# Kernel tuning notes

Hardware: AMD Instinct MI355X
Metric: run time of the kernel (lower is better)

## Reference

```python
"""Hybrid YOCO-style decoder trunk: causal multi-scale pooling layers, then dilated sliding-window attention layers over one shared K/V.

Inputs:
  x (BATCH, SEQ, D_MODEL) float32 residual stream; c (BATCH, D_MODEL) float32 per-sequence conditioning vector.
  Learned parameters are listed in setup_inputs().
Output:
  (BATCH, SEQ, D_MODEL) float32, the final-RMSNormed residual stream after DEPTH layers.

Layers 0..DEPTH//2-1 use the multi-scale pooling mixer. After the last of them (including its channel mixer) one
K/V set for all dilation branches is projected from the residual stream. Every later layer attends to that K/V with
its own query and output projections. Every layer ends with a gated FFN that has a causal depthwise convolution.
Every sub-layer uses RMSNorm pre-normalisation with adaLN shift/scale from c and an adaLN gate on the residual add.
"""
import math
import jax, jax.numpy as jnp
from jax import lax
import numpy as np

D_MODEL = 1024
BATCH = 8
SEQ = 4096
DEPTH = 4

N_POOL_LAYERS = DEPTH // 2
N_ATTN_LAYERS = DEPTH - N_POOL_LAYERS
POOL_WINDOWS = (2, 4, 8, 16)
N_POOL_GROUPS = len(POOL_WINDOWS)
POOL_GROUP_DIM = D_MODEL // N_POOL_GROUPS
BRANCHES = ((128, 1), (512, 4), (2048, 16))
N_BRANCHES = len(BRANCHES)
HEAD_DIM = 64
N_HEADS = D_MODEL // HEAD_DIM
D_ATTN = N_HEADS * HEAD_DIM
ATTN_BLOCK = 128
D_FF = 2816
CONV_WIDTH = 3
EPS = 1e-6
ADA_SCALE = 0.5


def _rmsnorm(x, g):
    x32 = x.astype(jnp.float32)
    y = x32 * lax.rsqrt(jnp.mean(x32 * x32, axis=-1, keepdims=True) + EPS)
    return (y * g.astype(jnp.float32)).astype(x.dtype)


def _modulate(h, shift, scale):
    return h * (1 + scale[:, None, :]) + shift[:, None, :]


def _alibi_slopes(n):
    """Standard ALiBi geometric slopes for n heads, sorted from steepest to shallowest."""
    def pow2(m):
        start = 2.0 ** (-(2.0 ** -(math.log2(m) - 3)))
        return [start ** (i + 1) for i in range(m)]
    if math.log2(n).is_integer():
        s = pow2(n)
    else:
        c = 2 ** math.floor(math.log2(n))
        s = pow2(c) + pow2(2 * c)[0::2][: n - c]
    s = np.asarray(s, dtype=np.float32)
    return -np.sort(-s)


def _pool_mixer(h, w_in, w_grp, scale, w_out):
    """Causal multi-scale pooling: per channel group, trailing mean over w positions minus the token itself."""
    b, s, _ = h.shape
    u = (h @ w_in).reshape(b, s, N_POOL_GROUPS, POOL_GROUP_DIM)
    u32 = u.astype(jnp.float32)
    csum = jnp.cumsum(u32, axis=1)
    t = jnp.arange(s)
    outs = []
    for g, w in enumerate(POOL_WINDOWS):
        cs = csum[:, :, g]
        lag = jnp.pad(cs, ((0, 0), (w, 0), (0, 0)))[:, :s]
        count = jnp.minimum(t + 1, w).astype(jnp.float32)[None, :, None]
        pooled = (cs - lag) / count - u32[:, :, g]
        outs.append(jnp.einsum('bsc,cd->bsd', pooled.astype(h.dtype), w_grp[g]))
    y = jnp.concatenate(outs, axis=-1) * scale
    return y @ w_out


def _causal_dwconv(a, w, bias):
    """Causal depthwise convolution over positions. a: (B, S, F); w: (CONV_WIDTH, F); bias: (F,)."""
    s = a.shape[1]
    ap = jnp.pad(a, ((0, 0), (CONV_WIDTH - 1, 0), (0, 0)))
    y = bias
    for k in range(CONV_WIDTH):
        y = y + ap[:, k:k + s] * w[k]
    return y


def _conv_ffn(h, w_up, conv_w, conv_b, w_down):
    a, v = jnp.split(h @ w_up, 2, axis=-1)
    a = _causal_dwconv(a, conv_w, conv_b)
    return (jax.nn.silu(a) * v) @ w_down


def _dilated_branch(q, k, v, window, dilation, slopes):
    """One dilation branch with causal ALiBi attention.

    Each query at position t attends to keys t, t-d, t-2d, ... , t-window.
    Keys are gathered by stride, splitting positions into d residue classes, and each strided
    subsequence gets a banded causal window of window//d steps, evaluated in blocks of ATTN_BLOCK
    queries against the previous and current key blocks.
    q, k, v: (B, S, H, hd); slopes: (H,). Returns out (B, S, H, hd) and log-denominator (B, S, H).
    """
    b, s, h, dh = q.shape
    n_steps = window // dilation
    blk = max(ATTN_BLOCK, n_steps)
    sub_len = s // dilation
    nb = -(-sub_len // blk)
    sub_pad = nb * blk

    def to_sub(t):
        t = t.reshape(b, sub_len, dilation, h, dh).transpose(0, 2, 1, 3, 4).reshape(b * dilation, sub_len, h, dh)
        return jnp.pad(t, ((0, 0), (0, sub_pad - sub_len), (0, 0), (0, 0)))

    def with_prev(t):
        tb = t.reshape(-1, nb, blk, h, dh)
        prev = jnp.pad(tb, ((0, 0), (1, 0), (0, 0), (0, 0), (0, 0)))[:, :nb]
        return jnp.concatenate([prev, tb], axis=2)

    qb = to_sub(q).reshape(-1, nb, blk, h, dh)
    kb = with_prev(to_sub(k))
    vb = with_prev(to_sub(v))

    scores = jnp.einsum('bnqhd,bnkhd->bnhqk', qb, kb).astype(jnp.float32) * (dh ** -0.5)
    qi = jnp.arange(blk)[:, None] + blk
    ki = jnp.arange(2 * blk)[None, :]
    delta = qi - ki
    key_idx = jnp.arange(nb)[:, None] * blk + jnp.arange(2 * blk)[None, :] - blk
    valid = ((delta >= 0) & (delta <= n_steps))[None] & (key_idx >= 0)[:, None, :]
    bias = -slopes[:, None, None] * (delta * dilation).astype(jnp.float32)[None]
    scores = jnp.where(valid[None, :, None], scores + bias[None, None], -jnp.inf)
    lse = jax.nn.logsumexp(scores, axis=-1)
    p = jnp.exp(scores - lse[..., None])
    out = jnp.einsum('bnhqk,bnkhd->bnqhd', p.astype(v.dtype), vb)

    out = out.reshape(b, dilation, sub_pad, h, dh)[:, :, :sub_len]
    out = out.transpose(0, 2, 1, 3, 4).reshape(b, s, h, dh)
    lse = lse.transpose(0, 1, 3, 2).reshape(b, dilation, sub_pad, h)[:, :, :sub_len]
    lse = lse.transpose(0, 2, 1, 3).reshape(b, s, h)
    return out, lse


def _dilated_attention(h, kv, w_q, w_o, slopes):
    """Mixture of dilations: per head slot, branch outputs weighted by their softmax denominators.

    h: (B, S, D); kv: (B, S, 2, N_BRANCHES, H, hd) shared; slopes: (N_BRANCHES, H).
    """
    b, s, _ = h.shape
    q = (h @ w_q).reshape(b, s, N_BRANCHES, N_HEADS, HEAD_DIM)
    outs, lses = [], []
    for g, (window, dil) in enumerate(BRANCHES):
        o, l = _dilated_branch(q[:, :, g], kv[:, :, 0, g], kv[:, :, 1, g], window, dil, slopes[g])
        outs.append(o)
        lses.append(l)
    wts = jax.nn.softmax(jnp.stack(lses, axis=0), axis=0)
    o = jnp.sum(wts[..., None] * jnp.stack(outs, axis=0).astype(jnp.float32), axis=0)
    return o.reshape(b, s, D_ATTN).astype(h.dtype) @ w_o


def setup_inputs(seed: int = 0) -> dict:
    key = jax.random.key(seed)
    ks = jax.random.split(key, 24)

    def nrm(k, shape, scale):
        return jax.random.normal(k, shape, jnp.float32) * scale

    D, F, G = D_MODEL, D_FF, N_BRANCHES
    return {
        "x": nrm(ks[0], (BATCH, SEQ, D), 1.0),
        "c": nrm(ks[1], (BATCH, D), 1.0),
        "ada_w": nrm(ks[2], (DEPTH, D, 6 * D), ADA_SCALE * D ** -0.5),
        "ada_b": nrm(ks[3], (DEPTH, 6 * D), 0.02),
        "norm1_g": 1.0 + nrm(ks[4], (DEPTH, D), 0.05),
        "norm2_g": 1.0 + nrm(ks[5], (DEPTH, D), 0.05),
        "pool_w_in": nrm(ks[6], (N_POOL_LAYERS, D, D), D ** -0.5),
        "pool_w_grp": nrm(ks[7], (N_POOL_LAYERS, N_POOL_GROUPS, POOL_GROUP_DIM, POOL_GROUP_DIM), POOL_GROUP_DIM ** -0.5),
        "pool_scale": 1.0 + nrm(ks[8], (N_POOL_LAYERS, D), 0.1),
        "pool_w_out": nrm(ks[9], (N_POOL_LAYERS, D, D), D ** -0.5),
        "kv_norm_g": 1.0 + nrm(ks[10], (D,), 0.05),
        "kv_ada_w": nrm(ks[11], (D, 2 * D), ADA_SCALE * D ** -0.5),
        "kv_ada_b": nrm(ks[12], (2 * D,), 0.02),
        "w_kv": nrm(ks[13], (D, 2 * G * D_ATTN), D ** -0.5),
        "attn_w_q": nrm(ks[14], (N_ATTN_LAYERS, D, G * D_ATTN), D ** -0.5),
        "attn_w_o": nrm(ks[15], (N_ATTN_LAYERS, D_ATTN, D), D_ATTN ** -0.5),
        "ffn_w_up": nrm(ks[16], (DEPTH, D, 2 * F), D ** -0.5),
        "ffn_conv_w": nrm(ks[17], (DEPTH, CONV_WIDTH, F), CONV_WIDTH ** -0.5),
        "ffn_conv_b": nrm(ks[18], (DEPTH, F), 0.02),
        "ffn_w_down": nrm(ks[19], (DEPTH, F, D), F ** -0.5),
        "final_g": 1.0 + nrm(ks[20], (D,), 0.05),
    }


def reference(x, c, ada_w, ada_b, norm1_g, norm2_g, pool_w_in, pool_w_grp, pool_scale, pool_w_out,
              kv_norm_g, kv_ada_w, kv_ada_b, w_kv, attn_w_q, attn_w_o,
              ffn_w_up, ffn_conv_w, ffn_conv_b, ffn_w_down, final_g):
    b, s, _ = x.shape
    cond = jax.nn.silu(c)
    slopes = jnp.asarray(_alibi_slopes(N_BRANCHES * N_HEADS)).reshape(N_BRANCHES, N_HEADS)
    kv = None
    for layer in range(DEPTH):
        mod = cond @ ada_w[layer] + ada_b[layer]
        sh1, sc1, g1, sh2, sc2, g2 = jnp.split(mod, 6, axis=-1)
        h = _modulate(_rmsnorm(x, norm1_g[layer]), sh1, sc1)
        if layer < N_POOL_LAYERS:
            y = _pool_mixer(h, pool_w_in[layer], pool_w_grp[layer], pool_scale[layer], pool_w_out[layer])
        else:
            if layer == N_POOL_LAYERS:
                kv_shift, kv_scale = jnp.split(cond @ kv_ada_w + kv_ada_b, 2, axis=-1)
                hkv = _modulate(_rmsnorm(x, kv_norm_g), kv_shift, kv_scale)
                kv = (hkv @ w_kv).reshape(b, s, 2, N_BRANCHES, N_HEADS, HEAD_DIM)
            j = layer - N_POOL_LAYERS
            y = _dilated_attention(h, kv, attn_w_q[j], attn_w_o[j], slopes)
        x = x + g1[:, None, :] * y
        h = _modulate(_rmsnorm(x, norm2_g[layer]), sh2, sc2)
        x = x + g2[:, None, :] * _conv_ffn(h, ffn_w_up[layer], ffn_conv_w[layer], ffn_conv_b[layer], ffn_w_down[layer])
    return _rmsnorm(x, final_g)
```

## Files before the change

kernel.hip:

```cpp
#include <hip/hip_runtime.h>
#include <hip/hip_cooperative_groups.h>
#include <cstdio>
#include <cstdint>
#include <cmath>
namespace cg = cooperative_groups;

#define LAS __attribute__((address_space(3)))
typedef unsigned short bf16_t;
typedef short bf16x8 __attribute__((ext_vector_type(8)));
typedef short s16x4 __attribute__((ext_vector_type(4)));
typedef float f32x4 __attribute__((ext_vector_type(4)));
typedef float f32x16 __attribute__((ext_vector_type(16)));
typedef unsigned u32x4 __attribute__((ext_vector_type(4)));
typedef unsigned u32x2 __attribute__((ext_vector_type(2)));

constexpr int SEQ = 4096, DM = 1024, NB = 8, MTOT = NB * SEQ, FF = 2816, NUP = 2 * FF, DEPTH = 4;
constexpr int MC = 16384;
constexpr float EPS = 1e-6f;
constexpr float LOG2E = 1.4426950408889634f;
constexpr int NTHREADS = 512, NWAVES = 8;
constexpr int LDS_BYTES = 147456;

constexpr size_t MiB = 1u << 20;
constexpr size_t WS_MOD = 0;
constexpr size_t WS_KVMOD = 4 * 8 * 6144 * 4;
constexpr size_t WS_BAR = 896 * 1024;
constexpr size_t WA_WIN = 1 * MiB;
constexpr size_t WA_WGRP = 5 * MiB;
constexpr size_t WA_WOUT = 6 * MiB;
constexpr size_t WA_WUP = 10 * MiB;
constexpr size_t WA_WDN = 32 * MiB;
constexpr size_t WA_H = 44 * MiB;
constexpr size_t WA_AV = 108 * MiB;
constexpr size_t WA_U = 108 * MiB, WA_PB = 172 * MiB, WA_Y = 236 * MiB;
constexpr size_t WB_WKV = 1 * MiB;
constexpr size_t WB_WQ = 13 * MiB;
constexpr size_t WB_WO = 25 * MiB;
constexpr size_t WB_WUP = 29 * MiB;
constexpr size_t WB_WDN = 51 * MiB;
constexpr size_t WB_H = 62 * MiB;
constexpr size_t WB_LSE = 94 * MiB;
constexpr size_t WB_KV = 97 * MiB;
constexpr size_t WB_Q = 289 * MiB;
constexpr size_t WB_AV = 289 * MiB;
constexpr size_t WB_H2 = 480 * MiB;
constexpr size_t WS_XTAIL = 128 * MiB;
constexpr size_t WS_HALO = 470 * MiB;
constexpr size_t WS_RAW0 = 474 * MiB;

__device__ __forceinline__ unsigned f2bf(float f) { unsigned u = __builtin_bit_cast(unsigned, f); return (u + 0x7fffu + ((u >> 16) & 1u)) >> 16; }
__device__ __forceinline__ unsigned cvt_pk_bf16(float lo, float hi) { unsigned r; asm volatile("v_cvt_pk_bf16_f32 %0, %1, %2" : "=v"(r) : "v"(lo), "v"(hi)); return r; }
__device__ __forceinline__ unsigned pk2(float lo, float hi) { unsigned r; asm("v_cvt_pk_bf16_f32 %0, %1, %2" : "=v"(r) : "v"(lo), "v"(hi)); return r; }
__device__ __forceinline__ float bflo(unsigned w) { return __builtin_bit_cast(float, w << 16); }
__device__ __forceinline__ float bfhi(unsigned w) { return __builtin_bit_cast(float, w & 0xffff0000u); }
__device__ __forceinline__ float wave_sum(float v) {
#pragma unroll
    for (int o = 1; o < 64; o <<= 1) v += __shfl_xor(v, o);
    return v;
}
#define LDS_WAIT() asm volatile("s_waitcnt lgkmcnt(0)" ::: "memory")

namespace pg8 {
constexpr int BM = 256, BK = 64, HALF = 128, HTB = HALF * BK * 2, STAGE_BYTES = 8 * HTB, NXCD = 8, WGM = 8;
__host__ __device__ __forceinline__ int lds_byte(int r, int c) { const int st = (r >> 4) * 2 + (c >> 5), rr = r & 15, cc = c & 31, ob = rr * 64 + cc * 2; return st * 1024 + (ob ^ (((ob >> 9) & 1) << 5)); }
__host__ __device__ __forceinline__ void stage_rc(int b, int& R, int& C) { const int st = b / 1024, sb = b % 1024, swz = sb ^ (((sb >> 9) & 1) << 5); R = (st >> 1) * 16 + swz / 64; C = (st & 1) * 32 + (swz % 64) / 2; }
__host__ __device__ __forceinline__ int perm32(int rho) { const int n = rho >> 4, i = rho & 15; return 8 * (i >> 2) + 4 * n + (i & 3); }

struct Unit { int pm, pn; };
struct Gemm { const bf16_t* A; const bf16_t* Bt; int M, N, K, lda, ldb, a_pn_koff; };

struct StaticOrder {
    int nM, nN, nwg, G, c;
    __device__ void init(int M, int N, int G_, int c_) { nM = M / BM; nN = N / BM; nwg = nM * nN; G = G_; c = c_; }
    __device__ bool next(int i, Unit& u) const {
        const long L = (long)i * G + c; if (L >= nwg) return false;
        int wgid = (int)L; { const int q = nwg / NXCD, r = nwg % NXCD, xcd = wgid % NXCD, off = wgid / NXCD; wgid = (xcd < r ? xcd * (q + 1) : r * (q + 1) + (xcd - r) * q) + off; }
        const int nig = WGM * nN, gid = wgid / nig, fm = gid * WGM, gsz = (nM - fm) < WGM ? (nM - fm) : WGM;
        u.pm = fm + ((wgid % nig) % gsz); u.pn = (wgid % nig) / gsz; return true;
    }
};

struct EpiBf16 {
    static constexpr bool PERM = true;
    bf16_t* O; int ldc; const float* cscale;
    __device__ __forceinline__ void operator()(const f32x4 (&acc)[2][2][4][2], const Unit& u, int wr, int wc, int fr, int fq) const {
        const int row0 = u.pm * BM + wr * 64 + fr; const int col0 = u.pn * BM + wc * 32 + 8 * fq;
        f32x4 sv[2][2];
#pragma unroll
        for (int bj = 0; bj < 2; ++bj)
#pragma unroll
            for (int n = 0; n < 2; ++n) sv[bj][n] = cscale ? *(const f32x4*)(cscale + col0 + bj * HALF + 4 * n) : (f32x4){1.f, 1.f, 1.f, 1.f};
#pragma unroll
        for (int ai = 0; ai < 2; ++ai)
#pragma unroll
            for (int m = 0; m < 4; ++m) { bf16_t* rowp = O + (size_t)(row0 + ai * HALF + m * 16) * ldc + col0;
#pragma unroll
                for (int bj = 0; bj < 2; ++bj) { const f32x4 v0 = acc[ai][bj][m][0] * sv[bj][0], v1 = acc[ai][bj][m][1] * sv[bj][1];
                    u32x4 w; w.x = cvt_pk_bf16(v0[0], v0[1]); w.y = cvt_pk_bf16(v0[2], v0[3]); w.z = cvt_pk_bf16(v1[0], v1[1]); w.w = cvt_pk_bf16(v1[2], v1[3]);
                    *(u32x4*)(rowp + bj * HALF) = w; } }
    }
};
struct EpiQKV {
    static constexpr bool PERM = true;
    bf16_t* O; size_t mat_stride; float scale;
    __device__ __forceinline__ void operator()(const f32x4 (&acc)[2][2][4][2], const Unit& u, int wr, int wc, int fr, int fq) const {
        const int colt = u.pn * BM; const int t = colt >> 10; const int g = t % 3; const int sh = 2 * g; const int dm1 = (1 << sh) - 1;
        const int hd0 = ((colt & 1023) >> 6) + (wc >> 1);
        bf16_t* base = O + (size_t)t * mat_stride + (size_t)hd0 * MC * 64 + (wc & 1) * 32 + 8 * fq;
        const int row0 = u.pm * BM + wr * 64 + fr;
#pragma unroll
        for (int ai = 0; ai < 2; ++ai)
#pragma unroll
            for (int m = 0; m < 4; ++m) { const int r = row0 + ai * HALF + m * 16; const int tt = r & 4095;
                const int dest = (r & ~4095) + ((tt & dm1) << (12 - sh)) + (tt >> sh);
                bf16_t* rowp = base + (size_t)dest * 64;
#pragma unroll
                for (int bj = 0; bj < 2; ++bj) { const f32x4 v0 = acc[ai][bj][m][0] * scale, v1 = acc[ai][bj][m][1] * scale;
                    u32x4 w; w.x = cvt_pk_bf16(v0[0], v0[1]); w.y = cvt_pk_bf16(v0[2], v0[3]); w.z = cvt_pk_bf16(v1[0], v1[1]); w.w = cvt_pk_bf16(v1[2], v1[3]);
                    *(u32x4*)(rowp + (size_t)bj * 2 * MC * 64) = w; } }
    }
};
template <bool BASE_F32>
struct EpiResid {
    static constexpr bool PERM = true;
    const float* base32; const bf16_t* base16; bf16_t* out; const float* gate; int row_base;
    __device__ __forceinline__ void operator()(const f32x4 (&acc)[2][2][4][2], const Unit& u, int wr, int wc, int fr, int fq) const {
        const int rowt = row_base + u.pm * BM; const int b = rowt >> 12;
        const int col0 = u.pn * BM + wc * 32 + 8 * fq; const int row0 = rowt + wr * 64 + fr;
        f32x4 gv[2][2];
#pragma unroll
        for (int bj = 0; bj < 2; ++bj)
#pragma unroll
            for (int n = 0; n < 2; ++n) gv[bj][n] = *(const f32x4*)(gate + (size_t)b * 6144 + col0 + bj * HALF + 4 * n);
        constexpr int NG = BASE_F32 ? 2 : 4;
#pragma unroll
        for (int rd = 0; rd < 8 / NG; ++rd) {
            u32x4 bw[NG][2]; f32x4 bf[BASE_F32 ? NG : 1][2][2];
#pragma unroll
            for (int mi = 0; mi < NG; ++mi) { const int gi = rd * NG + mi, ai = gi >> 2, m = gi & 3; const size_t off = (size_t)(row0 + ai * HALF + m * 16) * DM + col0;
#pragma unroll
                for (int bj = 0; bj < 2; ++bj) {
                    if (BASE_F32) { bf[BASE_F32 ? mi : 0][bj][0] = *(const f32x4*)(base32 + off + bj * HALF); bf[BASE_F32 ? mi : 0][bj][1] = *(const f32x4*)(base32 + off + bj * HALF + 4); }
                    else bw[mi][bj] = *(const u32x4*)(base16 + off + bj * HALF); } }
            asm volatile("" ::: "memory");
#pragma unroll
            for (int mi = 0; mi < NG; ++mi) { const int gi = rd * NG + mi, ai = gi >> 2, m = gi & 3; const size_t off = (size_t)(row0 + ai * HALF + m * 16) * DM + col0;
#pragma unroll
                for (int bj = 0; bj < 2; ++bj) {
                    f32x4 b0, b1;
                    if (BASE_F32) { b0 = bf[BASE_F32 ? mi : 0][bj][0]; b1 = bf[BASE_F32 ? mi : 0][bj][1]; }
                    else { const u32x4 w = bw[mi][bj]; b0 = (f32x4){bflo(w.x), bfhi(w.x), bflo(w.y), bfhi(w.y)}; b1 = (f32x4){bflo(w.z), bfhi(w.z), bflo(w.w), bfhi(w.w)}; }
                    const f32x4 v0 = b0 + gv[bj][0] * acc[ai][bj][m][0], v1 = b1 + gv[bj][1] * acc[ai][bj][m][1];
                    u32x4 w; w.x = cvt_pk_bf16(v0[0], v0[1]); w.y = cvt_pk_bf16(v0[2], v0[3]); w.z = cvt_pk_bf16(v1[0], v1[1]); w.w = cvt_pk_bf16(v1[2], v1[3]);
                    *(u32x4*)(out + off + bj * HALF) = w; } }
            asm volatile("" ::: "memory");
        }
    }
};

struct EpiConvGate {
    static constexpr bool PERM = true;
    bf16_t* G; const float* cw; const float* cb; float* halo; float* raw0; LAS float* xch;
    __device__ __forceinline__ void operator()(const f32x4 (&acc)[2][2][4][2], const Unit& u, int wr, int wc, int fr, int fq) const {
        const int lane = threadIdx.x & 63;
        const int colh = u.pn * 128 + wc * 32 + 8 * fq;
#define EA(ai, m, e) acc[ai][0][m][(e) >> 2][(e) & 3]
#define EV(ai, m, e) acc[ai][1][m][(e) >> 2][(e) & 3]
        if (fr >= 14) {
#pragma unroll
            for (int ai = 0; ai < 2; ++ai) { LAS float* xp = xch + ((((ai * 2 + wr) * 4 + wc) * 2 + (fr - 14)) * 4 + fq) * 8;
                *(LAS f32x4*)xp = acc[ai][0][3][0]; *(LAS f32x4*)(xp + 4) = acc[ai][0][3][1]; }
            if (wr == 1) { float* hp = halo + ((size_t)u.pm * 2 + (fr - 14)) * FF + colh; *(f32x4*)hp = acc[1][0][3][0]; *(f32x4*)(hp + 4) = acc[1][0][3][1]; }
        }
        asm volatile("s_waitcnt lgkmcnt(0)" ::: "memory"); __builtin_amdgcn_s_barrier(); asm volatile("" ::: "memory");
        f32x4 w0[2], w1[2], w2[2], bb[2];
#pragma unroll
        for (int nh = 0; nh < 2; ++nh) { const int colq = colh + 4 * nh; w0[nh] = *(const f32x4*)(cw + colq); w1[nh] = *(const f32x4*)(cw + FF + colq); w2[nh] = *(const f32x4*)(cw + 2 * FF + colq); bb[nh] = *(const f32x4*)(cb + colq); }
#pragma unroll
        for (int ai = 0; ai < 2; ++ai) {
            f32x4 q1[2], q2[2];
            const bool seam = (ai == 0 && wr == 0);
            if (!seam) { const int pai = wr == 1 ? ai : 0, pwr = wr == 1 ? 0 : 1; const LAS float* xp = xch + ((((pai * 2 + pwr) * 4 + wc) * 2) * 4 + fq) * 8;
#pragma unroll
                for (int nh = 0; nh < 2; ++nh) { const f32x4 p14 = *(const LAS f32x4*)(xp + 4 * nh), p15 = *(const LAS f32x4*)(xp + 32 + 4 * nh); q1[nh] = p15; q2[nh] = (fr == 1) ? p15 : p14; } }
// ... 162 lines not shown
    __syncthreads();
    for (int t = F.bid; t < 512; t += F.G) {
        const int L = t >> 8, kt = (t >> 4) & 15, nt = t & 15, k0 = kt * 64, n0 = nt * 64, g = k0 >> 8;
        const float* Wg = wgrp + (size_t)(L * 4 + g) * 65536 + (size_t)(k0 & 255) * 256;
        const float* Wo = wout + (size_t)L * DM * DM + (size_t)(g * 256) * DM + n0;
        const float* sc = pscale + L * DM + g * 256;
        const int n = F.tid & 63, kg = F.tid >> 6;
        float acc[8];
#pragma unroll
        for (int e = 0; e < 8; ++e) acc[e] = 0.f;
        for (int j0 = 0; j0 < 256; j0 += 64) {
#pragma unroll
            for (int i = 0; i < 8; ++i) { const int idx = F.tid + NTHREADS * i, r = idx >> 6, c = idx & 63;
                WgS[r * 64 + c] = Wg[(size_t)r * 256 + j0 + c];
                WoS[r * 64 + c] = Wo[(size_t)(j0 + r) * DM + c] * sc[j0 + r]; }
            __syncthreads();
#pragma unroll 8
            for (int j = 0; j < 64; ++j) { const float b = WoS[j * 64 + n];
#pragma unroll
                for (int e = 0; e < 8; ++e) acc[e] += WgS[(8 * kg + e) * 64 + j] * b; }
            __syncthreads();
        }
        *(u32x4*)(WT + (size_t)L * DM * DM + (size_t)(n0 + n) * DM + k0 + 8 * kg) = pack8(acc);
    }
}

__device__ __forceinline__ void mod_phase(const Ctx& F0, const float* c, const float* ada_w, const float* ada_b, const float* kv_ada_w, const float* kv_ada_b, float* mod, float* kvmod) {
    const Ctx F = relaunder(F0);
    LAS float* condT = (LAS float*)(F.lds + 131072 - 49152);
    LAS float* part = condT + 8192;
    __syncthreads();
    for (int i = F.tid; i < 8192; i += NTHREADS) { const int b = i >> 10, k = i & 1023; const float v = c[i]; condT[k * 8 + b] = v / (1.f + __expf(-v)); }
    __syncthreads();
    for (int it = F.bid; it < 416; it += F.G) {
        const float* W; const float* bias; float* outp; int N, cb;
        if (it < 384) { const int L = it / 96; cb = it % 96; W = ada_w + (size_t)L * 1024 * 6144; N = 6144; bias = ada_b + L * 6144; outp = mod + (size_t)L * 8 * 6144; }
        else { cb = it - 384; W = kv_ada_w; N = 2048; bias = kv_ada_b; outp = kvmod; }
        const int cl = F.tid & 63, kq = F.tid >> 6, col = cb * 64 + cl;
        float a0 = 0.f, a1 = 0.f, a2 = 0.f, a3 = 0.f, a4 = 0.f, a5 = 0.f, a6 = 0.f, a7 = 0.f;
#pragma unroll 16
        for (int k = kq * 128; k < kq * 128 + 128; ++k) {
            const float w = W[(size_t)k * N + col]; const f32x4 c0 = *(const LAS f32x4*)(condT + k * 8), c1 = *(const LAS f32x4*)(condT + k * 8 + 4);
            a0 += w * c0[0]; a1 += w * c0[1]; a2 += w * c0[2]; a3 += w * c0[3]; a4 += w * c1[0]; a5 += w * c1[1]; a6 += w * c1[2]; a7 += w * c1[3];
        }
        part[(kq * 8 + 0) * 64 + cl] = a0; part[(kq * 8 + 1) * 64 + cl] = a1; part[(kq * 8 + 2) * 64 + cl] = a2; part[(kq * 8 + 3) * 64 + cl] = a3;
        part[(kq * 8 + 4) * 64 + cl] = a4; part[(kq * 8 + 5) * 64 + cl] = a5; part[(kq * 8 + 6) * 64 + cl] = a6; part[(kq * 8 + 7) * 64 + cl] = a7;
        __syncthreads();
        { const int b = F.tid >> 6; float s = bias[cb * 64 + cl];
#pragma unroll
          for (int q = 0; q < 8; ++q) s += part[(q * 8 + b) * 64 + cl];
          outp[(size_t)b * N + cb * 64 + cl] = s; }
        __syncthreads();
    }
}

template <bool XBF16>
__device__ __forceinline__ void norm_phase(const Ctx& F0, const void* Xv, bf16_t* H, const float* g, const float* shift, const float* scale, int bstride, int row0, int nrows) {
    const Ctx F = relaunder(F0);
    const int gw = F.bid * NWAVES + F.wave, NGW = F.G * NWAVES;
    const int rpw = (nrows + NGW - 1) / NGW;
    int r = row0 + gw * rpw; const int rend = min(row0 + nrows, r + rpw);
    int curb = -1; f32x4 gs[4], shv[4];
    for (; r < rend; ++r) {
        const int b = r >> 12;
        if (b != curb) { curb = b;
#pragma unroll
            for (int j = 0; j < 4; ++j) { const int col = 4 * F.lane + 256 * j; const f32x4 gg = *(const f32x4*)(g + col), sc = *(const f32x4*)(scale + (size_t)b * bstride + col);
                gs[j] = gg * (sc + 1.f); shv[j] = *(const f32x4*)(shift + (size_t)b * bstride + col); } }
        f32x4 v[4]; float ss = 0.f;
        if (XBF16) { const u32x2* xr = (const u32x2*)((const bf16_t*)Xv + (size_t)r * DM) + F.lane;
#pragma unroll
            for (int j = 0; j < 4; ++j) { const u32x2 w = xr[64 * j]; v[j] = (f32x4){bflo(w.x), bfhi(w.x), bflo(w.y), bfhi(w.y)}; } }
        else { const f32x4* xr = (const f32x4*)((const float*)Xv + (size_t)r * DM) + F.lane;
#pragma unroll
            for (int j = 0; j < 4; ++j) v[j] = xr[64 * j]; }
#pragma unroll
        for (int j = 0; j < 4; ++j) ss += (v[j].x * v[j].x + v[j].y * v[j].y) + (v[j].z * v[j].z + v[j].w * v[j].w);
        const float rstd = 1.f / sqrtf(wave_sum(ss) * (1.f / DM) + EPS);
        u32x2* o8 = (u32x2*)(H + (size_t)(r - row0) * DM) + F.lane;
#pragma unroll
        for (int j = 0; j < 4; ++j) { const f32x4 y = v[j] * rstd * gs[j] + shv[j]; u32x2 w; w.x = pk2(y.x, y.y); w.y = pk2(y.z, y.w); o8[64 * j] = w; }
    }
}
__device__ __forceinline__ void norm_dual_phase(const Ctx& F0, const bf16_t* X, bf16_t* Ha, const float* ga, const float* shift_a, const float* scale_a, int bstride_a,
                                                bf16_t* Hb, const float* gb, const float* shift_b, const float* scale_b, int bstride_b, int row0, int nrows) {
    const Ctx F = relaunder(F0);
    const int gw = F.bid * NWAVES + F.wave, NGW = F.G * NWAVES;
    const int rpw = (nrows + NGW - 1) / NGW;
    int r = row0 + gw * rpw; const int rend = min(row0 + nrows, r + rpw);
    int curb = -1; f32x4 gsa[4], sha[4], gsb[4], shb[4];
    for (; r < rend; ++r) {
        const int b = r >> 12;
        if (b != curb) { curb = b;
#pragma unroll
            for (int j = 0; j < 4; ++j) { const int col = 4 * F.lane + 256 * j;
                gsa[j] = *(const f32x4*)(ga + col) * (*(const f32x4*)(scale_a + (size_t)b * bstride_a + col) + 1.f); sha[j] = *(const f32x4*)(shift_a + (size_t)b * bstride_a + col);
                gsb[j] = *(const f32x4*)(gb + col) * (*(const f32x4*)(scale_b + (size_t)b * bstride_b + col) + 1.f); shb[j] = *(const f32x4*)(shift_b + (size_t)b * bstride_b + col); } }
        f32x4 v[4]; float ss = 0.f;
        const u32x2* xr = (const u32x2*)(X + (size_t)r * DM) + F.lane;
#pragma unroll
        for (int j = 0; j < 4; ++j) { const u32x2 w = xr[64 * j]; v[j] = (f32x4){bflo(w.x), bfhi(w.x), bflo(w.y), bfhi(w.y)}; }
#pragma unroll
        for (int j = 0; j < 4; ++j) ss += (v[j].x * v[j].x + v[j].y * v[j].y) + (v[j].z * v[j].z + v[j].w * v[j].w);
        const float rstd = 1.f / sqrtf(wave_sum(ss) * (1.f / DM) + EPS);
        u32x2* oa = (u32x2*)(Ha + (size_t)(r - row0) * DM) + F.lane; u32x2* ob = (u32x2*)(Hb + (size_t)(r - row0) * DM) + F.lane;
#pragma unroll
        for (int j = 0; j < 4; ++j) { const f32x4 xn = v[j] * rstd; const f32x4 ya = xn * gsa[j] + sha[j], yb = xn * gsb[j] + shb[j];
            u32x2 wa; wa.x = pk2(ya.x, ya.y); wa.y = pk2(ya.z, ya.w); oa[64 * j] = wa;
            u32x2 wb; wb.x = pk2(yb.x, yb.y); wb.y = pk2(yb.z, yb.w); ob[64 * j] = wb; }
    }
}
__device__ __forceinline__ void final_norm_phase(const Ctx& F0, const bf16_t* Xs, int soff, float* out, const float* g, int r0, int r1) {
    const Ctx F = relaunder(F0);
    const int gw = F.bid * NWAVES + F.wave, NGW = F.G * NWAVES;
    f32x4 gs[4];
#pragma unroll
    for (int j = 0; j < 4; ++j) gs[j] = *(const f32x4*)(g + 4 * F.lane + 256 * j);
    for (int r = r0 + gw; r < r1; r += NGW) {
        const u32x2* xr = (const u32x2*)(Xs + (size_t)(r - soff) * DM) + F.lane;
        f32x4 v[4]; float ss = 0.f;
#pragma unroll
        for (int j = 0; j < 4; ++j) { const u32x2 w = xr[64 * j]; v[j] = (f32x4){bflo(w.x), bfhi(w.x), bflo(w.y), bfhi(w.y)}; ss += (v[j].x * v[j].x + v[j].y * v[j].y) + (v[j].z * v[j].z + v[j].w * v[j].w); }
        const float rstd = 1.f / sqrtf(wave_sum(ss) * (1.f / DM) + EPS);
        f32x4* orow = (f32x4*)(out + (size_t)r * DM) + F.lane;
#pragma unroll
        for (int j = 0; j < 4; ++j) orow[64 * j] = v[j] * rstd * gs[j];
    }
}
__device__ __forceinline__ void copy_rows_phase(const Ctx& F0, const bf16_t* src, bf16_t* dst, int nrows) {
    const Ctx F = relaunder(F0);
    const int gw = F.bid * NWAVES + F.wave, NGW = F.G * NWAVES;
    for (int r = gw; r < nrows; r += NGW) { const u32x4* s = (const u32x4*)(src + (size_t)r * DM) + F.lane; u32x4* d = (u32x4*)(dst + (size_t)r * DM) + F.lane; d[0] = s[0]; d[64] = s[64]; }
}
__device__ __forceinline__ void pool_phase(const Ctx& F0, const bf16_t* U, bf16_t* PB) {
    const Ctx F = relaunder(F0);
    const int nitems = (MTOT / 32) * 128;
    for (int it = F.bid * NTHREADS + F.tid; it < nitems; it += F.G * NTHREADS) {
        const int rb = it >> 7, ch = it & 127, t0 = rb * 32, col = ch * 8, w = 2 << (col >> 8), st0 = t0 & 4095;
        float sum[8];
#pragma unroll
        for (int e = 0; e < 8; ++e) sum[e] = 0.f;
        for (int j = 1; j <= w; ++j) if (st0 - j >= 0) { float f[8]; unpack8(*(const u32x4*)(U + (size_t)(t0 - j) * DM + col), f);
#pragma unroll
            for (int e = 0; e < 8; ++e) sum[e] += f[e]; }
        for (int i = 0; i < 32; ++i) {
            const int t = t0 + i, st = st0 + i; float ut[8]; unpack8(*(const u32x4*)(U + (size_t)t * DM + col), ut);
#pragma unroll
            for (int e = 0; e < 8; ++e) sum[e] += ut[e];
            if (st >= w) { float f[8]; unpack8(*(const u32x4*)(U + (size_t)(t - w) * DM + col), f);
#pragma unroll
                for (int e = 0; e < 8; ++e) sum[e] -= f[e]; }
            const float inv = 1.f / (float)min(st + 1, w); float o[8];
#pragma unroll
            for (int e = 0; e < 8; ++e) o[e] = sum[e] * inv - ut[e];
            *(u32x4*)(PB + (size_t)t * DM + col) = pack8(o);
        }
    }
}

template <class Sched>
__device__ __forceinline__ void conv_fix_units(const Ctx& F0, const Sched& S, bf16_t* G, const float* cw, const float* cb, const float* halo, const float* raw0, int row0) {
    const Ctx F = relaunder(F0);
    pg8::Unit u;
    for (int i = 0; S.next(i, u); ++i) {
        const int tile = u.pm;
        if (F.tid < 352) {
            const int col = F.tid * 8;
            const bool seq0 = (((row0 + tile * 256) & 4095) == 0);
            float h254[8], h255[8];
#pragma unroll
            for (int e = 0; e < 8; ++e) { h254[e] = 0.f; h255[e] = 0.f; }
            if (!seq0) { const float* hp = halo + ((size_t)(tile - 1) * 2) * FF + col;
#pragma unroll
                for (int e = 0; e < 8; ++e) { h254[e] = hp[e]; h255[e] = hp[FF + e]; } }
            const float* rp = raw0 + ((size_t)tile * 2) * NUP + col;
            float o0[8], o1[8];
#pragma unroll
            for (int e = 0; e < 8; ++e) { const float a0 = rp[e], v0 = rp[FF + e], a1 = rp[NUP + e], v1 = rp[NUP + FF + e];
                const float w0 = cw[col + e], w1 = cw[FF + col + e], w2 = cw[2 * FF + col + e], bb = cb[col + e];
                const float y0 = bb + w0 * h254[e] + w1 * h255[e] + w2 * a0, y1 = bb + w0 * h255[e] + w1 * a0 + w2 * a1;
                o0[e] = y0 / (1.f + __expf(-y0)) * v0; o1[e] = y1 / (1.f + __expf(-y1)) * v1; }
            *(u32x4*)(G + (size_t)(tile * 256) * FF + col) = pack8(o0); *(u32x4*)(G + (size_t)(tile * 256 + 1) * FF + col) = pack8(o1);
        }
    }
    asm volatile("s_waitcnt vmcnt(0)" ::: "memory");
    __syncthreads();
}

__device__ __forceinline__ int crow(int r, int hi) { return (r & 3) + 8 * (r >> 2) + 4 * hi; }
__device__ __forceinline__ void attn_phase(const Ctx& F0, bf16_t* Qc, const bf16_t* KVc, float* LSE) {
    const Ctx F = relaunder(F0);
    LAS unsigned char* lds = F.lds;
    const int tid = F.tid, lane = F.lane, wid = F.wave, q = lane & 31, hi = lane >> 5;
    constexpr size_t MAT = (size_t)MC * 1024;
    constexpr int VOFF = 49152, NUNITS = 3072;
    const int q4 = (lane & 15) >> 2, p4 = lane & 3, dc16 = (lane >> 4) & 1;
    const int slot_l = tid >> 3, c_l = tid & 7;
    u32x4 kreg[6], vreg[6]; bf16x8 qn[4];
#define ATT_DECODE(u, h, rb, g, sh, prow0, has_prev) const int h = (u) & 15, rb = ((u) >> 4) & 63, g = (u) >> 10, sh = 2 * g, prow0 = rb * 256; const bool has_prev = ((prow0 & ((4096 >> sh) - 1)) != 0)
#define ATT_ISSUE(u) do { ATT_DECODE(u, h_, rb_, g_, sh_, prow0_, hp_); \
        const bf16_t* Kg_ = KVc + (size_t)g_ * MAT + (size_t)h_ * MC * 64 + c_l * 8; const bf16_t* Vg_ = KVc + (size_t)(3 + g_) * MAT + (size_t)h_ * MC * 64 + c_l * 8; \
        _Pragma("unroll") for (int i = 0; i < 6; ++i) if (hp_ || i >= 2) { const long prow = (long)prow0_ - 128 + slot_l + 64 * i; kreg[i] = *(const u32x4*)(Kg_ + prow * 64); vreg[i] = *(const u32x4*)(Vg_ + prow * 64); } \
        const bf16_t* Qw_ = Qc + (size_t)g_ * MAT + ((size_t)h_ * MC + prow0_ + 32 * wid + q) * 64; \
        _Pragma("unroll") for (int s = 0; s < 4; ++s) qn[s] = *(const bf16x8*)(Qw_ + 16 * s + 8 * hi); } while (0)
    int u = F.bid;
    if (u < NUNITS) ATT_ISSUE(u);
    while (u < NUNITS) {
        ATT_DECODE(u, h, rb, g, sh, prow0, has_prev);
        bf16_t* Qw = Qc + (size_t)g * MAT + ((size_t)h * MC + prow0 + 32 * wid + q) * 64;
        bf16x8 qf[4];
#pragma unroll
        for (int s = 0; s < 4; ++s) qf[s] = qn[s];
#pragma unroll
        for (int i = 0; i < 6; ++i) if (has_prev || i >= 2) { const int slot = slot_l + 64 * i;
            *(LAS u32x4*)(lds + slot * 128 + ((c_l ^ ((slot >> 1) & 7)) << 4)) = kreg[i];
            *(LAS u32x4*)(lds + VOFF + slot * 128 + ((c_l << 4) ^ (((slot >> 1) & 1) << 6))) = vreg[i]; }
        __syncthreads();
        const int un = u + F.G;
        if (un < NUNITS) ATT_ISSUE(un);
        const int ii = g * 16 + h; const float ee = ii < 32 ? 0.125f * (float)(ii + 1) : 4.0f + 0.25f * (float)(ii - 31);
        const float slope2 = exp2f(-ee) * (float)(1 << sh) * LOG2E;
        float mx = -INFINITY, lsum = 0.f;
        f32x16 o0 = {0.f, 0.f, 0.f, 0.f, 0.f, 0.f, 0.f, 0.f, 0.f, 0.f, 0.f, 0.f, 0.f, 0.f, 0.f, 0.f}, o1 = o0;
        f32x16 cf;
#pragma unroll
        for (int r = 0; r < 16; ++r) cf[r] = slope2 * (float)crow(r, hi);
        const int qq = q - 4 * hi;
        const int i0 = has_prev ? 0 : (wid < 4 ? 4 - wid : 0);
#define ATT_TILE(i, MASKLO, MASKHI) do { \
            const int sb = 32 * wid + 32 * (i); \
            const float base = -slope2 * (float)(q + 128 - 32 * (i)); \
            f32x16 a; \
            _Pragma("unroll") for (int r = 0; r < 16; ++r) a[r] = cf[r] + base; \
            { const int slot = sb + q; \
              _Pragma("unroll") for (int s = 0; s < 4; ++s) { const int c = 2 * s + hi; const bf16x8 kf = *(const LAS bf16x8*)(lds + slot * 128 + ((c ^ ((slot >> 1) & 7)) << 4)); \
                  a = __builtin_amdgcn_mfma_f32_32x32x16_bf16(kf, qf[s], a, 0, 0, 0); } } \
            if (MASKHI) { _Pragma("unroll") for (int r = 0; r < 16; ++r) if (crow(r, 0) > qq) a[r] = -INFINITY; }     \
            if (MASKLO) { _Pragma("unroll") for (int r = 0; r < 16; ++r) if (crow(r, 0) < qq) a[r] = -INFINITY; }     \
            float tmax = fmaxf(fmaxf(a[0], a[1]), fmaxf(a[2], a[3])); \
            _Pragma("unroll") for (int r = 4; r < 16; r += 4) tmax = fmaxf(tmax, fmaxf(fmaxf(a[r], a[r + 1]), fmaxf(a[r + 2], a[r + 3]))); \
// ... 83 lines not shown
    if (threadIdx.x == 0) (void)xb_add(&bar[XB_XCNT(b.x)], 1u);
    return b;
}
__device__ __forceinline__ void xcd_barrier_complete(unsigned* bar, unsigned x, unsigned& nloc, unsigned& nx) {
    const unsigned G = gridDim.x * gridDim.y * gridDim.z;
    unsigned sum, cnt, mine, sp = 0u;
    for (;;) {
        sum = 0u; cnt = 0u; mine = 0u;
#pragma unroll
        for (unsigned j = 0; j < 16; ++j) { const unsigned c = xb_ld(&bar[XB_XCNT(j)]); sum += c; cnt += (c > 0u) ? 1u : 0u; mine = (j == x) ? c : mine; }
        if (sum == G) break;
        __builtin_amdgcn_s_sleep(1);
        if ((++sp & 255u) == 0u) { if (xb_ld(&bar[XB_TMO])) break; if (sp > XB_SPIN_CAP) { atomicAdd(&bar[XB_TMO], 1u); break; } }
    }
    nloc = mine > 0u ? mine : 1u; nx = cnt > 0u ? cnt : 1u;
}
__device__ __forceinline__ void xcd_barrier(const XcdBarrier& b) {
    asm volatile("s_waitcnt vmcnt(0)" ::: "memory");
    __syncthreads();
    int t0_ = threadIdx.x; asm volatile("" : "+v"(t0_));
    if (t0_ == 0) {
        unsigned* bar = b.bar; unsigned bx = b.x; asm volatile("" : "+s"(bx));
        __builtin_amdgcn_s_waitcnt(0);
        unsigned nloc = b.st[0], nx = b.st[1];
        if (nloc == 0u) { xcd_barrier_complete(bar, bx, nloc, nx); b.st[0] = nloc; b.st[1] = nx; }
        const unsigned old = xb_add(&bar[XB_XSUB(bx)], 1u);
        const unsigned gen = old / nloc;
        if (old + 1u == (gen + 1u) * nloc) {
            __builtin_amdgcn_fence(__ATOMIC_RELEASE, "agent");
            asm volatile("s_waitcnt vmcnt(0)" ::: "memory");
            const unsigned og = xb_add(&bar[XB_TOP], 1u);
            const unsigned tg = og / nx;
            if (og + 1u == (tg + 1u) * nx) xb_add(&bar[XB_TOPGEN], 1u);
            else XB_SPIN(xb_ld(&bar[XB_TOPGEN]) == tg, bar);
            __builtin_amdgcn_fence(__ATOMIC_ACQUIRE, "agent");
            xb_add(&bar[XB_XGEN(bx)], 1u);
            asm volatile("s_waitcnt vmcnt(0)" ::: "memory");
        } else {
            XB_SPIN(xb_ld(&bar[XB_XGEN(bx)]) == gen, bar);
            __builtin_amdgcn_fence(__ATOMIC_ACQUIRE, "agent");
            asm volatile("s_waitcnt vmcnt(0)" ::: "memory");
        }
    }
    __syncthreads();
}

struct Args { const float* in[21]; float* out; unsigned char* ws; };
enum { I_X = 0, I_C, I_ADAW, I_ADAB, I_N1G, I_N2G, I_PWIN, I_PWGRP, I_PSCALE, I_PWOUT, I_KVNG, I_KVADAW, I_KVADAB, I_WKV, I_WQ, I_WO, I_WUP, I_CONVW, I_CONVB, I_WDN, I_FING };

__global__ void __launch_bounds__(NTHREADS, 2) mega_fwd(Args a) {
    extern __shared__ __attribute__((aligned(16))) unsigned char lds_raw[];
    cg::grid_group grid = cg::this_grid();
    Ctx F; F.lds = (LAS unsigned char*)lds_raw; F.tid = threadIdx.x; F.lane = F.tid & 63; F.wave = __builtin_amdgcn_readfirstlane(F.tid >> 6); F.bid = blockIdx.x; F.G = gridDim.x;
    unsigned char* ws = a.ws;
    float* mod = (float*)(ws + WS_MOD); float* kvmod = (float*)(ws + WS_KVMOD);
    bf16_t* X = (bf16_t*)((unsigned char*)a.out + 64 * MiB);
    float* halo = (float*)(ws + WS_HALO); float* raw0 = (float*)(ws + WS_RAW0);
    LAS float* xch = (LAS float*)(F.lds + 131072 + 4096);
#define GSYNC_CG() do { asm volatile("s_waitcnt vmcnt(0)" ::: "memory"); grid.sync(); __builtin_amdgcn_fence(__ATOMIC_ACQUIRE, "agent"); } while (0)
#define GSYNC() xcd_barrier(bar)
    volatile LAS unsigned* MISC = (volatile LAS unsigned*)(F.lds + 131072 + 320);
    if (F.tid < 32) MISC[F.tid] = 0u;
    unsigned* barw = (unsigned*)(ws + WS_BAR);
    __syncthreads();

    for (int L = 0; L < 2; ++L) {
        transpose_matrix(F, a.in[I_PWIN] + (size_t)L * DM * DM, DM, DM, (bf16_t*)(ws + WA_WIN) + (size_t)L * DM * DM, 0);
        transpose_matrix<true>(F, a.in[I_WUP] + (size_t)L * DM * NUP, DM, NUP, (bf16_t*)(ws + WA_WUP) + (size_t)L * DM * NUP, 0);
        transpose_matrix(F, a.in[I_WDN] + (size_t)L * FF * DM, FF, DM, (bf16_t*)(ws + WA_WDN) + (size_t)L * FF * DM, 0);
    }
    fold_pool_weights(F, a.in[I_PWGRP], a.in[I_PSCALE], a.in[I_PWOUT], (bf16_t*)(ws + WA_WOUT));
    mod_phase(F, a.in[I_C], a.in[I_ADAW], a.in[I_ADAB], a.in[I_KVADAW], a.in[I_KVADAB], mod, kvmod);
    const XcdBarrier bar = xcd_barrier_post(barw, MISC + 8);
    if (a.ws == nullptr) GSYNC_CG();
    GSYNC();

    for (int L = 0; L < 2; ++L) {
        const float* modL = mod + (size_t)L * 8 * 6144;
        bf16_t* H = (bf16_t*)(ws + WA_H); bf16_t* U = (bf16_t*)(ws + WA_U); bf16_t* PB = (bf16_t*)(ws + WA_PB); bf16_t* AV = (bf16_t*)(ws + WA_AV);
        if (L == 0) norm_phase<false>(F, a.in[I_X], H, a.in[I_N1G] + L * DM, modL + 0, modL + 1024, 6144, 0, MTOT);
        else norm_phase<true>(F, X, H, a.in[I_N1G] + L * DM, modL + 0, modL + 1024, 6144, 0, MTOT);
        GSYNC();
        { pg8::Gemm g{H, (bf16_t*)(ws + WA_WIN) + (size_t)L * DM * DM, MTOT, DM, DM, DM, DM, 0}; pg8::StaticOrder S; S.init(MTOT, DM, F.G, F.bid);
          pg8::EpiBf16 E{U, DM, nullptr}; pg8::gemm_phase(F.lds, g, S, E); }
        GSYNC();
        pool_phase(F, U, PB);
        GSYNC();
        { pg8::Gemm g{PB, (bf16_t*)(ws + WA_WOUT) + (size_t)L * DM * DM, MTOT, DM, DM, DM, DM, 0}; pg8::StaticOrder S; S.init(MTOT, DM, F.G, F.bid);
          if (L == 0) { pg8::EpiResid<true> E{a.in[I_X], nullptr, X, modL + 2048, 0}; pg8::gemm_phase(F.lds, g, S, E); }
          else { pg8::EpiResid<false> E{nullptr, X, X, modL + 2048, 0}; pg8::gemm_phase(F.lds, g, S, E); } }
        GSYNC();
        norm_phase<true>(F, X, H, a.in[I_N2G] + L * DM, modL + 3072, modL + 4096, 6144, 0, MTOT);
        GSYNC();
        { pg8::Gemm g{H, (bf16_t*)(ws + WA_WUP) + (size_t)L * DM * NUP, MTOT, NUP, DM, DM, DM, 0}; pg8::StaticOrder S; S.init(MTOT, NUP, F.G, F.bid);
          pg8::EpiConvGate E{AV, a.in[I_CONVW] + (size_t)L * 3 * FF, a.in[I_CONVB] + (size_t)L * FF, halo, raw0, xch}; pg8::gemm_phase(F.lds, g, S, E); }
        GSYNC();
        { pg8::Gemm g{AV, (bf16_t*)(ws + WA_WDN) + (size_t)L * FF * DM, MTOT, DM, FF, FF, FF, 0}; pg8::StaticOrder S; S.init(MTOT, DM, F.G, F.bid);
          conv_fix_units(F, S, AV, a.in[I_CONVW] + (size_t)L * 3 * FF, a.in[I_CONVB] + (size_t)L * FF, halo, raw0, 0);
          pg8::EpiResid<false> E{nullptr, X, X, modL + 5120, 0}; pg8::gemm_phase(F.lds, g, S, E); }
        GSYNC();
    }

    transpose_matrix(F, a.in[I_WKV], DM, 6144, (bf16_t*)(ws + WB_WKV), 0);
    for (int j = 0; j < 2; ++j) {
        transpose_matrix(F, a.in[I_WQ] + (size_t)j * DM * 3072, DM, 3072, (bf16_t*)(ws + WB_WQ) + (size_t)j * DM * 3072, 0);
        transpose_matrix(F, a.in[I_WO] + (size_t)j * DM * DM, DM, DM, (bf16_t*)(ws + WB_WO) + (size_t)j * DM * DM, 0);
        transpose_matrix<true>(F, a.in[I_WUP] + (size_t)(2 + j) * DM * NUP, DM, NUP, (bf16_t*)(ws + WB_WUP) + (size_t)j * DM * NUP, 0);
        transpose_matrix(F, a.in[I_WDN] + (size_t)(2 + j) * FF * DM, FF, DM, (bf16_t*)(ws + WB_WDN) + (size_t)j * FF * DM, 0);
    }
    __syncthreads();

    for (int c = 0; c < 2; ++c) {
        const int row0 = c * MC;
        bf16_t* H = (bf16_t*)(ws + WB_H); bf16_t* KVc = (bf16_t*)(ws + WB_KV); bf16_t* Qc = (bf16_t*)(ws + WB_Q); bf16_t* AV = (bf16_t*)(ws + WB_AV); float* LSE = (float*)(ws + WB_LSE);
        bf16_t* H2 = (bf16_t*)(ws + WB_H2);
        { const float* mod2 = mod + (size_t)2 * 8 * 6144;
          norm_dual_phase(F, X, H, a.in[I_KVNG], kvmod + 0, kvmod + 1024, 2048, H2, a.in[I_N1G] + 2 * DM, mod2 + 0, mod2 + 1024, 6144, row0, MC); }
        GSYNC();
        { pg8::Gemm g{H, (bf16_t*)(ws + WB_WKV), MC, 6144, DM, DM, DM, 0}; pg8::StaticOrder S; S.init(MC, 6144, F.G, F.bid);
          pg8::EpiQKV E{KVc, (size_t)MC * 1024, 1.0f}; pg8::gemm_phase(F.lds, g, S, E); }
        { pg8::Gemm g{H2, (bf16_t*)(ws + WB_WQ), MC, 3072, DM, DM, DM, 0}; pg8::StaticOrder S; S.init(MC, 3072, F.G, F.bid);
          pg8::EpiQKV E{Qc, (size_t)MC * 1024, 0.125f * LOG2E}; pg8::gemm_phase(F.lds, g, S, E); }
        GSYNC();
        for (int j = 0; j < 2; ++j) {
            const int L = 2 + j; const float* modL = mod + (size_t)L * 8 * 6144;
            if (j == 1) {
                norm_phase<true>(F, X, H, a.in[I_N1G] + L * DM, modL + 0, modL + 1024, 6144, row0, MC);
                GSYNC();
                { pg8::Gemm g{H, (bf16_t*)(ws + WB_WQ) + (size_t)j * DM * 3072, MC, 3072, DM, DM, DM, 0}; pg8::StaticOrder S; S.init(MC, 3072, F.G, F.bid);
                  pg8::EpiQKV E{Qc, (size_t)MC * 1024, 0.125f * LOG2E}; pg8::gemm_phase(F.lds, g, S, E); }
                GSYNC();
            }
            attn_phase(F, Qc, KVc, LSE);
            GSYNC();
            merge_phase(F, Qc, LSE, H);
            GSYNC();
            { pg8::Gemm g{H, (bf16_t*)(ws + WB_WO) + (size_t)j * DM * DM, MC, DM, DM, DM, DM, 0}; pg8::StaticOrder S; S.init(MC, DM, F.G, F.bid);
              pg8::EpiResid<false> E{nullptr, X, X, modL + 2048, row0}; pg8::gemm_phase(F.lds, g, S, E); }
            GSYNC();
            norm_phase<true>(F, X, H, a.in[I_N2G] + L * DM, modL + 3072, modL + 4096, 6144, row0, MC);
            GSYNC();
            { pg8::Gemm g{H, (bf16_t*)(ws + WB_WUP) + (size_t)j * DM * NUP, MC, NUP, DM, DM, DM, 0}; pg8::StaticOrder S; S.init(MC, NUP, F.G, F.bid);
              pg8::EpiConvGate E{AV, a.in[I_CONVW] + (size_t)L * 3 * FF, a.in[I_CONVB] + (size_t)L * FF, halo, raw0, xch}; pg8::gemm_phase(F.lds, g, S, E); }
            GSYNC();
            { pg8::Gemm g{AV, (bf16_t*)(ws + WB_WDN) + (size_t)j * FF * DM, MC, DM, FF, FF, FF, 0}; pg8::StaticOrder S; S.init(MC, DM, F.G, F.bid);
              conv_fix_units(F, S, AV, a.in[I_CONVW] + (size_t)L * 3 * FF, a.in[I_CONVB] + (size_t)L * FF, halo, raw0, row0);
              bf16_t* Xo = (c == 1 && j == 1) ? (bf16_t*)(ws + WS_XTAIL) - (size_t)MC * DM : X;
              pg8::EpiResid<false> E{nullptr, X, Xo, modL + 5120, row0}; pg8::gemm_phase(F.lds, g, S, E); }
            GSYNC();
        }
    }
    final_norm_phase(F, X, 0, a.out, a.in[I_FING], 0, MC);
    GSYNC();
    final_norm_phase(F, (const bf16_t*)(ws + WS_XTAIL), MC, a.out, a.in[I_FING], MC, MTOT);
}

extern "C" void kernel_launch(void* const* d_in, const int* in_sizes, int n_in, void* d_out, int out_size, void* d_ws, size_t ws_size, hipStream_t stream) {
    static int grid = 0;
    if (grid == 0) {
        int dev = 0, cus = 0, per_cu = 0;
        if (n_in != 21 || out_size != MTOT * DM || ws_size < 512 * MiB) { fprintf(stderr, "kernel_launch: unexpected problem (n_in %d, out %d, ws %zu)\n", n_in, out_size, ws_size); grid = -1; return; }
        if (hipGetDevice(&dev) != hipSuccess || hipDeviceGetAttribute(&cus, hipDeviceAttributeMultiprocessorCount, dev) != hipSuccess) { grid = -1; return; }
        if (hipFuncSetAttribute((const void*)mega_fwd, hipFuncAttributeMaxDynamicSharedMemorySize, LDS_BYTES) != hipSuccess) { fprintf(stderr, "kernel_launch: hipFuncSetAttribute failed\n"); grid = -1; return; }
        if (hipOccupancyMaxActiveBlocksPerMultiprocessor(&per_cu, (const void*)mega_fwd, NTHREADS, LDS_BYTES) != hipSuccess || per_cu < 1) { fprintf(stderr, "kernel_launch: occupancy query says %d\n", per_cu); per_cu = 1; }
        (void)hipGetLastError();
        grid = cus;
    }
    if (grid < 0) return;
    Args a{};
    for (int i = 0; i < 21; ++i) a.in[i] = (const float*)d_in[i];
    a.out = (float*)d_out; a.ws = (unsigned char*)d_ws;
    if (hipMemsetAsync((unsigned char*)d_ws + WS_BAR, 0, XCD_BAR_WORDS * 4, stream) != hipSuccess) { fprintf(stderr, "kernel_launch: memset of the barrier words failed\n"); return; }
    void* args[] = {&a};
    hipError_t e = hipLaunchCooperativeKernel((const void*)mega_fwd, dim3(grid), dim3(NTHREADS), args, LDS_BYTES, stream);
    if (e != hipSuccess) fprintf(stderr, "kernel_launch: cooperative launch failed: %s (grid %d)\n", hipGetErrorString(e), grid);
}
```

Baseline: 4.650 ms.

## Fuse causal pooling into input-projection GEMM epilogue with boundary fix-up pass

The pooling mixer's trailing-mean computation moves into the epilogue of the pool input-projection GEMM. Each tile writes U, barriers, then computes the pooled output for its interior rows from U. A fix-up pass before the output-projection GEMM recomputes the first rows of each tile, which need rows owned by other tiles. This removes a grid-wide sync and a separate pool pass at the cost of extra epilogue work and a fix-up. It also replaces the dual-output norm with two separate norm_phase calls, which reads X twice.

New measurement: 4.598 ms. Within noise of the previous version (-1.1%).

```diff
diff --git a/kernel.hip b/kernel.hip
--- a/kernel.hip
+++ b/kernel.hip
@@ -100,6 +100,41 @@
                     *(u32x4*)(rowp + bj * HALF) = w; } }
     }
 };
+struct EpiPoolU {
+    static constexpr bool PERM = true;
+    bf16_t* U; bf16_t* PB;
+    __device__ __forceinline__ void operator()(const f32x4 (&acc)[2][2][4][2], const Unit& u, int wr, int wc, int fr, int fq) const {
+        const int row0 = u.pm * BM + wr * 64 + fr; const int col0 = u.pn * BM + wc * 32 + 8 * fq;
+#pragma unroll
+        for (int ai = 0; ai < 2; ++ai)
+#pragma unroll
+            for (int m = 0; m < 4; ++m) { bf16_t* rowp = U + (size_t)(row0 + ai * HALF + m * 16) * DM + col0;
+#pragma unroll
+                for (int bj = 0; bj < 2; ++bj) { const f32x4 v0 = acc[ai][bj][m][0], v1 = acc[ai][bj][m][1];
+                    u32x4 w; w.x = cvt_pk_bf16(v0[0], v0[1]); w.y = cvt_pk_bf16(v0[2], v0[3]); w.z = cvt_pk_bf16(v1[0], v1[1]); w.w = cvt_pk_bf16(v1[2], v1[3]);
+                    *(u32x4*)(rowp + bj * HALF) = w; } }
+        asm volatile("s_waitcnt vmcnt(0)" ::: "memory"); __builtin_amdgcn_s_barrier(); asm volatile("" ::: "memory");
+        const int tid = ((wr * 4 + wc) * 64) + fq * 16 + fr, ch = tid & 31, seg = tid >> 5;
+        if (seg >= 1) {
+            const int w = 2 << u.pn, col = u.pn * BM + ch * 8; const size_t t0 = (size_t)u.pm * BM + seg * 16;
+            const float inv = 1.f / (float)w;
+            float sum[8];
+#pragma unroll
+            for (int e = 0; e < 8; ++e) sum[e] = 0.f;
+            for (int j = 1; j <= w; ++j) { const u32x4 x = *(const u32x4*)(U + (t0 - j) * DM + col);
+                sum[0] += bflo(x.x); sum[1] += bfhi(x.x); sum[2] += bflo(x.y); sum[3] += bfhi(x.y); sum[4] += bflo(x.z); sum[5] += bfhi(x.z); sum[6] += bflo(x.w); sum[7] += bfhi(x.w); }
+            for (int i = 0; i < 16; ++i) { const size_t t = t0 + i;
+                const u32x4 x = *(const u32x4*)(U + t * DM + col), y = *(const u32x4*)(U + (t - w) * DM + col);
+                const float ut[8] = {bflo(x.x), bfhi(x.x), bflo(x.y), bfhi(x.y), bflo(x.z), bfhi(x.z), bflo(x.w), bfhi(x.w)};
+                const float ul[8] = {bflo(y.x), bfhi(y.x), bflo(y.y), bfhi(y.y), bflo(y.z), bfhi(y.z), bflo(y.w), bfhi(y.w)};
+                float o[8];
+#pragma unroll
+                for (int e = 0; e < 8; ++e) { sum[e] += ut[e] - ul[e]; o[e] = sum[e] * inv - ut[e]; }
+                u32x4 wv; wv.x = cvt_pk_bf16(o[0], o[1]); wv.y = cvt_pk_bf16(o[2], o[3]); wv.z = cvt_pk_bf16(o[4], o[5]); wv.w = cvt_pk_bf16(o[6], o[7]);
+                *(u32x4*)(PB + t * DM + col) = wv; }
+        }
+    }
+};
 struct EpiQKV {
     static constexpr bool PERM = true;
     bf16_t* O; size_t mat_stride; float scale;
@@ -428,34 +463,6 @@
         for (int j = 0; j < 4; ++j) { const f32x4 y = v[j] * rstd * gs[j] + shv[j]; u32x2 w; w.x = pk2(y.x, y.y); w.y = pk2(y.z, y.w); o8[64 * j] = w; }
     }
 }
-__device__ __forceinline__ void norm_dual_phase(const Ctx& F0, const bf16_t* X, bf16_t* Ha, const float* ga, const float* shift_a, const float* scale_a, int bstride_a,
-                                                bf16_t* Hb, const float* gb, const float* shift_b, const float* scale_b, int bstride_b, int row0, int nrows) {
-    const Ctx F = relaunder(F0);
-    const int gw = F.bid * NWAVES + F.wave, NGW = F.G * NWAVES;
-    const int rpw = (nrows + NGW - 1) / NGW;
-    int r = row0 + gw * rpw; const int rend = min(row0 + nrows, r + rpw);
-    int curb = -1; f32x4 gsa[4], sha[4], gsb[4], shb[4];
-    for (; r < rend; ++r) {
-        const int b = r >> 12;
-        if (b != curb) { curb = b;
-#pragma unroll
-            for (int j = 0; j < 4; ++j) { const int col = 4 * F.lane + 256 * j;
-                gsa[j] = *(const f32x4*)(ga + col) * (*(const f32x4*)(scale_a + (size_t)b * bstride_a + col) + 1.f); sha[j] = *(const f32x4*)(shift_a + (size_t)b * bstride_a + col);
-                gsb[j] = *(const f32x4*)(gb + col) * (*(const f32x4*)(scale_b + (size_t)b * bstride_b + col) + 1.f); shb[j] = *(const f32x4*)(shift_b + (size_t)b * bstride_b + col); } }
-        f32x4 v[4]; float ss = 0.f;
-        const u32x2* xr = (const u32x2*)(X + (size_t)r * DM) + F.lane;
-#pragma unroll
-        for (int j = 0; j < 4; ++j) { const u32x2 w = xr[64 * j]; v[j] = (f32x4){bflo(w.x), bfhi(w.x), bflo(w.y), bfhi(w.y)}; }
-#pragma unroll
-        for (int j = 0; j < 4; ++j) ss += (v[j].x * v[j].x + v[j].y * v[j].y) + (v[j].z * v[j].z + v[j].w * v[j].w);
-        const float rstd = 1.f / sqrtf(wave_sum(ss) * (1.f / DM) + EPS);
-        u32x2* oa = (u32x2*)(Ha + (size_t)(r - row0) * DM) + F.lane; u32x2* ob = (u32x2*)(Hb + (size_t)(r - row0) * DM) + F.lane;
-#pragma unroll
-        for (int j = 0; j < 4; ++j) { const f32x4 xn = v[j] * rstd; const f32x4 ya = xn * gsa[j] + sha[j], yb = xn * gsb[j] + shb[j];
-            u32x2 wa; wa.x = pk2(ya.x, ya.y); wa.y = pk2(ya.z, ya.w); oa[64 * j] = wa;
-            u32x2 wb; wb.x = pk2(yb.x, yb.y); wb.y = pk2(yb.z, yb.w); ob[64 * j] = wb; }
-    }
-}
 __device__ __forceinline__ void final_norm_phase(const Ctx& F0, const bf16_t* Xs, int soff, float* out, const float* g, int r0, int r1) {
     const Ctx F = relaunder(F0);
     const int gw = F.bid * NWAVES + F.wave, NGW = F.G * NWAVES;
@@ -502,6 +509,34 @@
             *(u32x4*)(PB + (size_t)t * DM + col) = pack8(o);
         }
     }
+}
+
+template <class Sched>
+__device__ __forceinline__ void pool_fix_units(const Ctx& F0, const Sched& S, const bf16_t* U, bf16_t* PB) {
+    const Ctx F = relaunder(F0);
+    pg8::Unit u;
+    for (int i = 0; S.next(i, u); ++i) {
+        const int ch = F.tid & 127, rq = F.tid >> 7, col = ch * 8, w = 2 << (col >> 8);
+        const int t0 = u.pm * 256 + 4 * rq, st0 = t0 & 4095;
+        float sum[8];
+#pragma unroll
+        for (int e = 0; e < 8; ++e) sum[e] = 0.f;
+        for (int j = 1; j <= w; ++j) if (st0 - j >= 0) { float f[8]; unpack8(*(const u32x4*)(U + (size_t)(t0 - j) * DM + col), f);
+#pragma unroll
+            for (int e = 0; e < 8; ++e) sum[e] += f[e]; }
+        for (int k = 0; k < 4; ++k) { const int t = t0 + k, st = st0 + k; float ut[8]; unpack8(*(const u32x4*)(U + (size_t)t * DM + col), ut);
+#pragma unroll
+            for (int e = 0; e < 8; ++e) sum[e] += ut[e];
+            if (st >= w) { float f[8]; unpack8(*(const u32x4*)(U + (size_t)(t - w) * DM + col), f);
+#pragma unroll
+                for (int e = 0; e < 8; ++e) sum[e] -= f[e]; }
+            const float inv = 1.f / (float)min(st + 1, w); float o[8];
+#pragma unroll
+            for (int e = 0; e < 8; ++e) o[e] = sum[e] * inv - ut[e];
+            *(u32x4*)(PB + (size_t)t * DM + col) = pack8(o); }
+    }
+    asm volatile("s_waitcnt vmcnt(0)" ::: "memory");
+    __syncthreads();
 }
 
 template <class Sched>
@@ -751,11 +786,10 @@
         else norm_phase<true>(F, X, H, a.in[I_N1G] + L * DM, modL + 0, modL + 1024, 6144, 0, MTOT);
         GSYNC();
         { pg8::Gemm g{H, (bf16_t*)(ws + WA_WIN) + (size_t)L * DM * DM, MTOT, DM, DM, DM, DM, 0}; pg8::StaticOrder S; S.init(MTOT, DM, F.G, F.bid);
-          pg8::EpiBf16 E{U, DM, nullptr}; pg8::gemm_phase(F.lds, g, S, E); }
-        GSYNC();
-        pool_phase(F, U, PB);
+          pg8::EpiPoolU E{U, PB}; pg8::gemm_phase(F.lds, g, S, E); }
         GSYNC();
         { pg8::Gemm g{PB, (bf16_t*)(ws + WA_WOUT) + (size_t)L * DM * DM, MTOT, DM, DM, DM, DM, 0}; pg8::StaticOrder S; S.init(MTOT, DM, F.G, F.bid);
+          pool_fix_units(F, S, U, PB);
           if (L == 0) { pg8::EpiResid<true> E{a.in[I_X], nullptr, X, modL + 2048, 0}; pg8::gemm_phase(F.lds, g, S, E); }
           else { pg8::EpiResid<false> E{nullptr, X, X, modL + 2048, 0}; pg8::gemm_phase(F.lds, g, S, E); } }
         GSYNC();
@@ -784,7 +818,8 @@
         bf16_t* H = (bf16_t*)(ws + WB_H); bf16_t* KVc = (bf16_t*)(ws + WB_KV); bf16_t* Qc = (bf16_t*)(ws + WB_Q); bf16_t* AV = (bf16_t*)(ws + WB_AV); float* LSE = (float*)(ws + WB_LSE);
         bf16_t* H2 = (bf16_t*)(ws + WB_H2);
         { const float* mod2 = mod + (size_t)2 * 8 * 6144;
-          norm_dual_phase(F, X, H, a.in[I_KVNG], kvmod + 0, kvmod + 1024, 2048, H2, a.in[I_N1G] + 2 * DM, mod2 + 0, mod2 + 1024, 6144, row0, MC); }
+          norm_phase<true>(F, X, H, a.in[I_KVNG], kvmod + 0, kvmod + 1024, 2048, row0, MC);
+          norm_phase<true>(F, X, H2, a.in[I_N1G] + 2 * DM, mod2 + 0, mod2 + 1024, 6144, row0, MC); }
         GSYNC();
         { pg8::Gemm g{H, (bf16_t*)(ws + WB_WKV), MC, 6144, DM, DM, DM, 0}; pg8::StaticOrder S; S.init(MC, 6144, F.G, F.bid);
           pg8::EpiQKV E{KVc, (size_t)MC * 1024, 1.0f}; pg8::gemm_phase(F.lds, g, S, E); }
```
